# Kernel optimization log

Measured on AMD Instinct MI355X. Metric: run time of the kernel, lower is better.

The kernel has to match this reference:

```python
"""Hybrid bidirectional encoder trunk (2 layers), applied with shared weights to two request batches.

Each layer (post-norm, DeepNorm):  x <- LayerNorm(ALPHA * x + W_out( g_a * A(x) + g_r * R(x) ))
  one combined input projection of x gives: q/k/v for 3 dilated head groups, attention SiLU gate,
  recurrent-branch input, recurrent SiLU gate, and the two per-channel merge-gate logits.
  A: LongNet-style dilated sliding-window attention, head groups (window, dilation) = (128,1),(512,4),(2048,16),
     keys gathered by stride (residue classes), +-window/2 tokens each side, T5 relative bias (shared table),
     groups combined per head slot with weights proportional to their softmax denominators; SiLU gated; projected to D_MODEL.
  R: centred width-4 depthwise conv, then forward and backward RG-LRU scans (separate gates / Lambda), summed; SiLU gated;
     projected to D_MODEL.
Inputs : x_prompt (BATCH, SEQ, D_MODEL), x_sample (DEC_BATCH, DEC_SEQ, D_MODEL), weights.
Outputs: (y_prompt (BATCH, SEQ, D_MODEL), y_sample (DEC_BATCH, DEC_SEQ, D_MODEL)).
"""
import jax, jax.numpy as jnp
from jax import lax
import numpy as np

D_MODEL = 2048
BATCH = 1
SEQ = 8192
DEPTH = 2
DEC_BATCH = 2
DEC_SEQ = 16384

HEAD_DIM = 128
HEADS_PER_GROUP = 4
DILATED_GROUPS = ((128, 1), (512, 4), (2048, 16))
N_GROUPS = len(DILATED_GROUPS)
N_ATTN_HEADS = N_GROUPS * HEADS_PER_GROUP
D_ATTN = N_ATTN_HEADS * HEAD_DIM
D_ATTN_OUT = HEADS_PER_GROUP * HEAD_DIM
Q_BLOCK = 64
NEG_INF = -1e30
D_RNN = D_MODEL
N_RNN_BLOCKS = 16
RNN_BLOCK = D_RNN // N_RNN_BLOCKS
CONV_WIDTH = 4
CONV_LEFT = 2
LRU_C = 8.0
REL_BUCKETS = 32
REL_MAX_DIST = 1024
ALPHA = (2.0 * DEPTH) ** 0.25
BETA = (8.0 * DEPTH) ** -0.25
LN_EPS = 1e-5
SPLITS = (D_ATTN, 2 * D_ATTN, 3 * D_ATTN, 3 * D_ATTN + D_ATTN_OUT,
          3 * D_ATTN + D_ATTN_OUT + D_RNN, 3 * D_ATTN + D_ATTN_OUT + 2 * D_RNN)
N_IN = 3 * D_ATTN + D_ATTN_OUT + 2 * D_RNN + 2 * D_MODEL


def t5_bucket(rel):
    """T5 bidirectional relative-position bucket for integer offsets rel = key - query (numpy, static)."""
    nb = REL_BUCKETS // 2
    max_exact = nb // 2
    ret = (rel > 0).astype(np.int32) * nb
    n = np.abs(rel)
    large = max_exact + (np.log(np.maximum(n, max_exact) / max_exact)
                         / np.log(REL_MAX_DIST / max_exact) * (nb - max_exact)).astype(np.int32)
    large = np.minimum(large, nb - 1)
    return (ret + np.where(n < max_exact, n, large)).astype(np.int32)


def layer_norm(x, g, b):
    xf = x.astype(jnp.float32)
    mu = jnp.mean(xf, -1, keepdims=True)
    var = jnp.mean(jnp.square(xf - mu), -1, keepdims=True)
    return ((xf - mu) * lax.rsqrt(var + LN_EPS) * g + b).astype(x.dtype)


def banded_attention(q, k, v, bias_tab, half):
    """Sliding-window attention, |i-j| <= half, on sequences q,k,v: (N, L, H, E).
    bias_tab: (2*half+1, H) bias per offset. Returns o (N, L, H, E) f32 and lse (N, L, H) f32."""
    N, L, H, E = q.shape
    nb = -(-L // Q_BLOCK)
    Lp = nb * Q_BLOCK
    W = Q_BLOCK + 2 * half
    qb = jnp.pad(q, ((0, 0), (0, Lp - L), (0, 0), (0, 0))).reshape(N, nb, Q_BLOCK, H, E)
    pad_kv = ((0, 0), (half, Lp - L + half), (0, 0), (0, 0))
    idx = np.arange(nb)[:, None] * Q_BLOCK + np.arange(W)[None, :]
    kb = jnp.pad(k, pad_kv)[:, idx]
    vb = jnp.pad(v, pad_kv)[:, idx].astype(jnp.float32)
    off = np.arange(W)[None, :] - half - np.arange(Q_BLOCK)[:, None]
    kpos = idx - half
    valid = (np.abs(off) <= half)[None] & ((kpos >= 0) & (kpos < L))[:, None, :]
    bias = jnp.transpose(bias_tab[np.clip(off, -half, half) + half], (2, 0, 1)).astype(jnp.float32)
    s = jnp.einsum('nbqhe,nbkhe->nbhqk', qb, kb, preferred_element_type=jnp.float32) * (E ** -0.5)
    s = jnp.where(valid[None, :, None], s + bias[None, None], NEG_INF)
    m = jnp.max(s, -1, keepdims=True)
    p = jnp.exp(s - m)
    den = jnp.sum(p, -1, keepdims=True)
    o = jnp.einsum('nbhqk,nbkhe->nbqhe', p, vb) / jnp.transpose(den, (0, 1, 3, 2, 4))
    lse = jnp.transpose((m + jnp.log(den))[..., 0], (0, 1, 3, 2))
    return o.reshape(N, Lp, H, E)[:, :L], lse.reshape(N, Lp, H)[:, :L]


def dilated_attention(q, k, v, rel_bias):
    """q,k,v: (B, S, N_ATTN_HEADS, E). Returns (B, S, HEADS_PER_GROUP, E)."""
    B, S, _, E = q.shape
    outs, lses = [], []
    for g, (window, dil) in enumerate(DILATED_GROUPS):
        half = window // (2 * dil)
        L = S // dil
        hs = slice(g * HEADS_PER_GROUP, (g + 1) * HEADS_PER_GROUP)
        tab = rel_bias[t5_bucket(np.arange(-half, half + 1) * dil)][:, hs]

        def split(t):
            return t[:, :, hs].reshape(B, L, dil, HEADS_PER_GROUP, E).transpose(0, 2, 1, 3, 4) \
                .reshape(B * dil, L, HEADS_PER_GROUP, E)

        o, lse = banded_attention(split(q), split(k), split(v), tab, half)
        outs.append(o.reshape(B, dil, L, HEADS_PER_GROUP, E).transpose(0, 2, 1, 3, 4)
                    .reshape(B, S, HEADS_PER_GROUP, E))
        lses.append(lse.reshape(B, dil, L, HEADS_PER_GROUP).transpose(0, 2, 1, 3)
                    .reshape(B, S, HEADS_PER_GROUP))
    wts = jax.nn.softmax(jnp.stack(lses), axis=0)
    return jnp.sum(wts[..., None] * jnp.stack(outs), axis=0)


def _lin_combine(c1, c2):
    a1, b1 = c1
    a2, b2 = c2
    return a1 * a2, a2 * b1 + b2


def rglru(xc, w_gate, b_gate, lam, reverse):
    """RG-LRU over positions. xc: (B, S, D_RNN) f32; w_gate (2, NB, RB, RB); b_gate (2, NB, RB); lam (D_RNN,)."""
    B, S, _ = xc.shape
    xb = xc.reshape(B, S, N_RNN_BLOCKS, RNN_BLOCK)
    gates = jax.nn.sigmoid(jnp.einsum('bsnc,gncd->gbsnd', xb, w_gate.astype(jnp.float32))
                           + b_gate.astype(jnp.float32)[:, None, None])
    r = gates[0].reshape(B, S, D_RNN)
    i = gates[1].reshape(B, S, D_RNN)
    log_a = -LRU_C * r * jax.nn.softplus(-lam.astype(jnp.float32))
    a = jnp.exp(log_a)
    b = jnp.sqrt(-jnp.expm1(2.0 * log_a)) * (i * xc)
    _, h = lax.associative_scan(_lin_combine, (a, b), axis=1, reverse=reverse)
    return h


def encoder_layer(x, w_in, b_in, conv_w, conv_b, lru_w, lru_b, lru_lam,
                  w_attn_o, w_rnn_o, w_out, ln_g, ln_b, rel_bias):
    B, S, _ = x.shape
    z = x @ w_in + b_in
    q, k, v, ga, xr, gr, gm = jnp.split(z, SPLITS, axis=-1)
    hshape = (B, S, N_ATTN_HEADS, HEAD_DIM)
    oa = dilated_attention(q.reshape(hshape), k.reshape(hshape), v.reshape(hshape), rel_bias)
    ya = (oa.reshape(B, S, D_ATTN_OUT).astype(x.dtype) * jax.nn.silu(ga)) @ w_attn_o
    xp = jnp.pad(xr, ((0, 0), (CONV_LEFT, CONV_WIDTH - 1 - CONV_LEFT), (0, 0)))
    xc = conv_b + sum(xp[:, j:j + S] * conv_w[j] for j in range(CONV_WIDTH))
    xc = xc.astype(jnp.float32)
    h = rglru(xc, lru_w[0], lru_b[0], lru_lam[0], False) + rglru(xc, lru_w[1], lru_b[1], lru_lam[1], True)
    yr = (h.astype(x.dtype) * jax.nn.silu(gr)) @ w_rnn_o
    g = jax.nn.sigmoid(gm).reshape(B, S, 2, D_MODEL)
    out = (g[:, :, 0] * ya + g[:, :, 1] * yr) @ w_out
    return layer_norm(ALPHA * x + out, ln_g, ln_b)


def setup_inputs(seed: int = 0) -> dict:
    key = jax.random.key(seed)
    ks = jax.random.split(key, 16)
    f32 = jnp.float32
    x_prompt = jax.random.normal(ks[0], (BATCH, SEQ, D_MODEL), f32)
    x_sample = jax.random.normal(ks[1], (DEC_BATCH, DEC_SEQ, D_MODEL), f32)
    w_in = jax.random.normal(ks[2], (DEPTH, D_MODEL, N_IN), f32) * D_MODEL ** -0.5
    w_in = w_in.at[:, :, 2 * D_ATTN:3 * D_ATTN].multiply(BETA)
    b_in = 0.01 * jax.random.normal(ks[3], (DEPTH, N_IN), f32)
    conv_w = jax.random.normal(ks[4], (DEPTH, CONV_WIDTH, D_RNN), f32) * CONV_WIDTH ** -0.5
    conv_b = 0.01 * jax.random.normal(ks[5], (DEPTH, D_RNN), f32)
    lru_w = jax.random.normal(ks[6], (DEPTH, 2, 2, N_RNN_BLOCKS, RNN_BLOCK, RNN_BLOCK), f32) * RNN_BLOCK ** -0.5
    lru_b = 0.01 * jax.random.normal(ks[7], (DEPTH, 2, 2, N_RNN_BLOCKS, RNN_BLOCK), f32)
    a_c = jax.random.uniform(ks[8], (DEPTH, 2, D_RNN), f32, minval=0.9, maxval=0.999)
    s = a_c ** (1.0 / LRU_C)
    lru_lam = jnp.log(s) - jnp.log1p(-s)
    w_attn_o = jax.random.normal(ks[9], (DEPTH, D_ATTN_OUT, D_MODEL), f32) * (D_ATTN_OUT ** -0.5) * BETA
    w_rnn_o = jax.random.normal(ks[10], (DEPTH, D_RNN, D_MODEL), f32) * (D_RNN ** -0.5) * BETA
    w_out = jax.random.normal(ks[11], (DEPTH, D_MODEL, D_MODEL), f32) * (D_MODEL ** -0.5) * BETA
    ln_g = 1.0 + 0.02 * jax.random.normal(ks[12], (DEPTH, D_MODEL), f32)
    ln_b = 0.02 * jax.random.normal(ks[13], (DEPTH, D_MODEL), f32)
    rel_bias = 0.1 * jax.random.normal(ks[14], (REL_BUCKETS, N_ATTN_HEADS), f32)
    return {"x_prompt": x_prompt, "x_sample": x_sample, "w_in": w_in, "b_in": b_in,
            "conv_w": conv_w, "conv_b": conv_b, "lru_w": lru_w, "lru_b": lru_b, "lru_lam": lru_lam,
            "w_attn_o": w_attn_o, "w_rnn_o": w_rnn_o, "w_out": w_out,
            "ln_g": ln_g, "ln_b": ln_b, "rel_bias": rel_bias}


def trunk(x, w_in, b_in, conv_w, conv_b, lru_w, lru_b, lru_lam, w_attn_o, w_rnn_o, w_out, ln_g, ln_b, rel_bias):
    for l in range(DEPTH):
        x = encoder_layer(x, w_in[l], b_in[l], conv_w[l], conv_b[l], lru_w[l], lru_b[l], lru_lam[l],
                          w_attn_o[l], w_rnn_o[l], w_out[l], ln_g[l], ln_b[l], rel_bias)
    return x


def reference(x_prompt, x_sample, w_in, b_in, conv_w, conv_b, lru_w, lru_b, lru_lam,
              w_attn_o, w_rnn_o, w_out, ln_g, ln_b, rel_bias):
    y_prompt = trunk(x_prompt, w_in, b_in, conv_w, conv_b, lru_w, lru_b, lru_lam,
                     w_attn_o, w_rnn_o, w_out, ln_g, ln_b, rel_bias)
    y_sample = trunk(x_sample, w_in, b_in, conv_w, conv_b, lru_w, lru_b, lru_lam,
                     w_attn_o, w_rnn_o, w_out, ln_g, ln_b, rel_bias)
    return (y_prompt, y_sample)
```

## Files before the change

kernel.hip:

```cpp
#include <hip/hip_runtime.h>
#include <hip/hip_cooperative_groups.h>
#include <cstdio>
#include <cstdint>
namespace cg = cooperative_groups;

#define LAS __attribute__((address_space(3)))
typedef unsigned short bf16_t;
typedef short bf16x8 __attribute__((ext_vector_type(8)));
typedef short s16x4 __attribute__((ext_vector_type(4)));
typedef float f32x4 __attribute__((ext_vector_type(4)));
typedef float f32x2 __attribute__((ext_vector_type(2)));
typedef unsigned u32x4 __attribute__((ext_vector_type(4)));
typedef unsigned u32x2 __attribute__((ext_vector_type(2)));

constexpr int DM = 2048, NIN = 13312, NTOK = 40960;
constexpr int C_Q = 0, C_K = 1536, C_V = 3072, C_GA = 4608, C_XR = 5120, C_GR = 7168, C_GM = 9216;
constexpr int C_TA = 1536;
constexpr int C_M = C_XR;
constexpr float ALPHA = 1.4142135623730951f, LN_EPS = 1e-5f;
constexpr float LOG2E = 1.4426950408889634f, LN2 = 0.6931471805599453f;

constexpr size_t MiB = 1u << 20;
constexpr size_t WS_BIAS = 1 * MiB, WS_WIN = 2 * MiB, WS_WA = 106 * MiB, WS_WR = 110 * MiB, WS_WO = 126 * MiB, WS_LW = 142 * MiB,
                 WS_XB = 146 * MiB, WS_Z = 306 * MiB, WS_LSE = 722 * MiB, WS_AGG = 723 * MiB, WS_CARRY = 731 * MiB, WS_END = 735 * MiB;
constexpr int LDS_BYTES = 147456;

__device__ const unsigned char T5B[3][129] = {
{11,11,11,11,11,11,11,11,11,11,11,11,11,11,11,10,10,10,10,10,10,10,10,10,10,10,10,10,10,10,10,10,10,10,10,10,10,10,9,9,9,9,9,9,9,9,9,9,9,9,8,8,8,8,8,8,8,7,6,5,4,3,2,1,0,17,18,19,20,21,22,23,24,24,24,24,24,24,24,25,25,25,25,25,25,25,25,25,25,25,25,26,26,26,26,26,26,26,26,26,26,26,26,26,26,26,26,26,26,26,26,26,26,26,27,27,27,27,27,27,27,27,27,27,27,27,27,27,27},
{13,13,13,13,13,13,13,13,13,13,13,13,13,13,13,13,13,13,13,13,13,13,13,12,12,12,12,12,12,12,12,12,12,12,12,12,12,12,12,12,12,12,11,11,11,11,11,11,11,11,11,11,10,10,10,10,10,10,9,9,9,8,8,4,0,20,24,24,25,25,25,26,26,26,26,26,26,27,27,27,27,27,27,27,27,27,27,28,28,28,28,28,28,28,28,28,28,28,28,28,28,28,28,28,28,28,29,29,29,29,29,29,29,29,29,29,29,29,29,29,29,29,29,29,29,29,29,29,29},
{15,15,15,15,15,15,15,15,15,15,15,15,15,15,15,15,15,15,15,15,15,15,15,15,15,15,15,15,15,15,14,14,14,14,14,14,14,14,14,14,14,14,14,14,14,13,13,13,13,13,13,13,13,13,12,12,12,12,12,11,11,10,10,9,0,25,26,26,27,27,28,28,28,28,28,29,29,29,29,29,29,29,29,29,30,30,30,30,30,30,30,30,30,30,30,30,30,30,30,31,31,31,31,31,31,31,31,31,31,31,31,31,31,31,31,31,31,31,31,31,31,31,31,31,31,31,31,31,31}};

__device__ __forceinline__ unsigned cvt_pk_bf16(float lo, float hi) { unsigned r; asm volatile("v_cvt_pk_bf16_f32 %0, %1, %2" : "=v"(r) : "v"(lo), "v"(hi)); return r; }
__device__ __forceinline__ float bf_lo(unsigned u) { return __uint_as_float(u << 16); }
__device__ __forceinline__ float bf_hi(unsigned u) { return __uint_as_float(u & 0xffff0000u); }
__device__ __forceinline__ float bf1(bf16_t u) { return __uint_as_float(((unsigned)u) << 16); }
__device__ __forceinline__ float sigm(float x) { return __builtin_amdgcn_rcpf(1.0f + __expf(-x)); }
__device__ __forceinline__ float silu(float x) { return x * sigm(x); }

namespace pg8 {
constexpr int BM = 256, BK = 64, HALF = 128, HTB = HALF * BK * 2, STAGE_BYTES = 8 * HTB, NXCD = 8, WGM = 8;
__host__ __device__ __forceinline__ int lds_byte(int r, int c) { const int st = (r >> 4) * 2 + (c >> 5), rr = r & 15, cc = c & 31, ob = rr * 64 + cc * 2; return st * 1024 + (ob ^ (((ob >> 9) & 1) << 5)); }
__host__ __device__ __forceinline__ void stage_rc(int b, int& R, int& C) { const int st = b / 1024, sb = b % 1024, swz = sb ^ (((sb >> 9) & 1) << 5); R = (st >> 1) * 16 + swz / 64; C = (st & 1) * 32 + (swz % 64) / 2; }
__host__ __device__ __forceinline__ int perm32(int rho) { const int n = rho >> 4, i = rho & 15; return 8 * (i >> 2) + 4 * n + (i & 3); }

struct Unit { int pm, pn; };
struct Gemm { const bf16_t* A; const bf16_t* Bt; int M, N, K, lda; };

struct StaticOrder {
    int nM, nN, nwg, G, c;
    __host__ __device__ void init(int M, int N, int G_, int c_) { nM = M / BM; nN = N / BM; nwg = nM * nN; G = G_; c = c_; }
    __host__ __device__ bool next(int i, Unit& u) const {
        const long L = (long)i * G + c; if (L >= nwg) return false;
        int wgid = (int)L; { const int q = nwg / NXCD, r = nwg % NXCD, xcd = wgid % NXCD, off = wgid / NXCD; wgid = (xcd < r ? xcd * (q + 1) : r * (q + 1) + (xcd - r) * q) + off; }
        const int nig = WGM * nN, gid = wgid / nig, fm = gid * WGM, gsz = (nM - fm) < WGM ? (nM - fm) : WGM;
        u.pm = fm + ((wgid % nig) % gsz); u.pn = (wgid % nig) / gsz; return true;
    }
};

struct EpiIn {
    bf16_t* O; int ldc; const float* bias;
    __device__ __forceinline__ void operator()(const f32x4 (&acc)[2][2][4][2], const Unit& u, int wr, int wc, int fr, int fq) const {
        const int row0 = u.pm * BM + wr * 64 + fr; const int col0 = u.pn * BM + wc * 32 + 8 * fq;
        f32x4 bv[2][2];
#pragma unroll
        for (int bj = 0; bj < 2; ++bj)
#pragma unroll
            for (int n = 0; n < 2; ++n) bv[bj][n] = *(const f32x4*)(bias + col0 + bj * HALF + 4 * n);
#pragma unroll
        for (int ai = 0; ai < 2; ++ai)
#pragma unroll
            for (int m = 0; m < 4; ++m) { bf16_t* rowp = O + (size_t)(row0 + ai * HALF + m * 16) * ldc + col0;
#pragma unroll
                for (int bj = 0; bj < 2; ++bj) { const f32x4 v0 = acc[ai][bj][m][0] + bv[bj][0], v1 = acc[ai][bj][m][1] + bv[bj][1];
                    u32x4 w; w.x = cvt_pk_bf16(v0[0], v0[1]); w.y = cvt_pk_bf16(v0[2], v0[3]); w.z = cvt_pk_bf16(v1[0], v1[1]); w.w = cvt_pk_bf16(v1[2], v1[3]);
                    *(u32x4*)(rowp + bj * HALF) = w; } }
    }
};
struct EpiGateA {
    bf16_t* Z;
    __device__ __forceinline__ void operator()(const f32x4 (&acc)[2][2][4][2], const Unit& u, int wr, int wc, int fr, int fq) const {
        const int row0 = u.pm * BM + wr * 64 + fr; const int col0 = u.pn * BM + wc * 32 + 8 * fq;
#pragma unroll
        for (int ai = 0; ai < 2; ++ai)
#pragma unroll
            for (int m = 0; m < 4; ++m) { bf16_t* zr = Z + (size_t)(row0 + ai * HALF + m * 16) * NIN + col0;
#pragma unroll
                for (int bj = 0; bj < 2; ++bj) { const f32x4 v0 = acc[ai][bj][m][0], v1 = acc[ai][bj][m][1];
                    const u32x4 g = *(const u32x4*)(zr + C_GM + bj * HALF);
                    u32x4 w; w.x = cvt_pk_bf16(v0[0] * sigm(bf_lo(g.x)), v0[1] * sigm(bf_hi(g.x))); w.y = cvt_pk_bf16(v0[2] * sigm(bf_lo(g.y)), v0[3] * sigm(bf_hi(g.y)));
                    w.z = cvt_pk_bf16(v1[0] * sigm(bf_lo(g.z)), v1[1] * sigm(bf_hi(g.z))); w.w = cvt_pk_bf16(v1[2] * sigm(bf_lo(g.w)), v1[3] * sigm(bf_hi(g.w)));
                    *(u32x4*)(zr + C_TA + bj * HALF) = w; } }
    }
};
struct EpiGateR {
    bf16_t* Z;
    __device__ __forceinline__ void operator()(const f32x4 (&acc)[2][2][4][2], const Unit& u, int wr, int wc, int fr, int fq) const {
        const int row0 = u.pm * BM + wr * 64 + fr; const int col0 = u.pn * BM + wc * 32 + 8 * fq;
#pragma unroll
        for (int ai = 0; ai < 2; ++ai)
#pragma unroll
            for (int m = 0; m < 4; ++m) { bf16_t* zr = Z + (size_t)(row0 + ai * HALF + m * 16) * NIN + col0;
#pragma unroll
                for (int bj = 0; bj < 2; ++bj) { const f32x4 v0 = acc[ai][bj][m][0], v1 = acc[ai][bj][m][1];
                    const u32x4 g = *(const u32x4*)(zr + C_GM + DM + bj * HALF);
                    const u32x4 t = *(const u32x4*)(zr + C_TA + bj * HALF);
                    u32x4 w; w.x = cvt_pk_bf16(bf_lo(t.x) + v0[0] * sigm(bf_lo(g.x)), bf_hi(t.x) + v0[1] * sigm(bf_hi(g.x)));
                    w.y = cvt_pk_bf16(bf_lo(t.y) + v0[2] * sigm(bf_lo(g.y)), bf_hi(t.y) + v0[3] * sigm(bf_hi(g.y)));
                    w.z = cvt_pk_bf16(bf_lo(t.z) + v1[0] * sigm(bf_lo(g.z)), bf_hi(t.z) + v1[1] * sigm(bf_hi(g.z)));
                    w.w = cvt_pk_bf16(bf_lo(t.w) + v1[2] * sigm(bf_lo(g.w)), bf_hi(t.w) + v1[3] * sigm(bf_hi(g.w)));
                    *(u32x4*)(zr + C_M + bj * HALF) = w; } }
    }
};
struct EpiRes {
    const float* xin; float* out;
    __device__ __forceinline__ void operator()(const f32x4 (&acc)[2][2][4][2], const Unit& u, int wr, int wc, int fr, int fq) const {
        const int row0 = u.pm * BM + wr * 64 + fr; const int col0 = u.pn * BM + wc * 32 + 8 * fq;
#pragma unroll
        for (int ai = 0; ai < 2; ++ai)
#pragma unroll
            for (int m = 0; m < 4; ++m) { const size_t off = (size_t)(row0 + ai * HALF + m * 16) * DM + col0;
#pragma unroll
                for (int bj = 0; bj < 2; ++bj) {
                    const f32x4 x0 = *(const f32x4*)(xin + off + bj * HALF), x1 = *(const f32x4*)(xin + off + bj * HALF + 4);
                    const f32x4 o0 = x0 * ALPHA + acc[ai][bj][m][0], o1 = x1 * ALPHA + acc[ai][bj][m][1];
                    *(f32x4*)(out + off + bj * HALF) = o0; *(f32x4*)(out + off + bj * HALF + 4) = o1; } }
    }
};

template <class Epi>
__device__ __forceinline__ void gemm_phase(LAS unsigned char* lds, const Gemm g, const StaticOrder& S, const Epi& E) {
    int tid = threadIdx.x; asm volatile("" : "+v"(tid));
    const int wid = __builtin_amdgcn_readfirstlane(tid >> 6), lane = tid & 63, wr = wid >> 2, wc = wid & 3, fr = lane & 15, fq = lane >> 4;
    const int K = g.K, nt = K / BK, lda = g.lda;
    unsigned voffA[2], voffB[2];
#pragma unroll
    for (int i = 0; i < 2; ++i) { int R, C; stage_rc(tid * 16 + i * 8192, R, C); const int Rb = (R & ~31) + perm32(R & 31);
        voffA[i] = (unsigned)(R * lda + C) * 2u; voffB[i] = (unsigned)(Rb * K + C) * 2u; }
    const size_t kstep = (size_t)(BK * 2);
    const size_t hstepA = (size_t)HALF * lda * 2, hstepB = (size_t)HALF * K * 2;
    const size_t tstepA = 2 * hstepA, tstepB = 2 * hstepB;
    const unsigned ldsw = (unsigned)wid * 1024u;
    const int aoff = lds_byte(wr * 64 + fr, fq * 8), boff = lds_byte(wc * 32 + fr, fq * 8);
#define PG8_SA(b, h) (((b) * 2 + (h)) * HTB)
#define PG8_SB(b, h) ((4 + (b) * 2 + (h)) * HTB)
#define PG8_STAGE(bufoff, gbase, voff) do { _Pragma("unroll") for (int _i = 0; _i < 2; ++_i) \
        __builtin_amdgcn_global_load_lds((const unsigned*)((const char*)(gbase) + (voff)[_i]), (LAS unsigned*)(lds + (bufoff) + ldsw + _i * 8192), 16, 0, 0); } while (0)
#define PG8_LDA(dst, b, h) do { _Pragma("unroll") for (int m = 0; m < 4; ++m) _Pragma("unroll") for (int k = 0; k < 2; ++k) dst[m][k] = *(const LAS bf16x8*)(lds + PG8_SA(b, h) + aoff + m * 2048 + k * 1024); } while (0)
#define PG8_LDB(dst, b, h) do { _Pragma("unroll") for (int n = 0; n < 2; ++n) _Pragma("unroll") for (int k = 0; k < 2; ++k) dst[n][k] = *(const LAS bf16x8*)(lds + PG8_SB(b, h) + boff + n * 2048 + k * 1024); } while (0)
#define PG8_MMA(ai, bj, At, Bt) do { __builtin_amdgcn_s_setprio(1); _Pragma("unroll") for (int m = 0; m < 4; ++m) _Pragma("unroll") for (int n = 0; n < 2; ++n) _Pragma("unroll") for (int k = 0; k < 2; ++k) \
        acc[ai][bj][m][n] = __builtin_amdgcn_mfma_f32_16x16x32_bf16(Bt[n][k], At[m][k], acc[ai][bj][m][n], 0, 0, 0); __builtin_amdgcn_s_setprio(0); } while (0)
#define PG8_WAIT_V(n) asm volatile("s_waitcnt vmcnt(" #n ")" ::: "memory")
#define PG8_WAIT_L(n) asm volatile("s_waitcnt lgkmcnt(" #n ")" ::: "memory")
#define PG8_BAR __builtin_amdgcn_s_barrier()
#define PG8_SCHED __builtin_amdgcn_sched_barrier(0)
    Unit cur, nxt; int ui = 0;
    if (!S.next(0, cur)) return;
    f32x4 acc[2][2][4][2];
#pragma unroll
    for (int a = 0; a < 2; ++a)
#pragma unroll
        for (int b = 0; b < 2; ++b)
#pragma unroll
            for (int m = 0; m < 4; ++m)
#pragma unroll
                for (int n = 0; n < 2; ++n) acc[a][b][m][n] = (f32x4){0.f, 0.f, 0.f, 0.f};
    bf16x8 At[4][2], B0[2][2], B1[2][2];
    const char* cA = (const char*)g.A + (size_t)cur.pm * tstepA; const char* cB = (const char*)g.Bt + (size_t)cur.pn * tstepB;
    PG8_STAGE(PG8_SB(0, 0), cB, voffB); PG8_STAGE(PG8_SB(0, 1), cB + hstepB, voffB); PG8_STAGE(PG8_SA(0, 0), cA, voffA); PG8_STAGE(PG8_SA(0, 1), cA + hstepA, voffA);
    if (wr == 1) PG8_BAR;
    PG8_WAIT_V(2); PG8_BAR;
    PG8_STAGE(PG8_SB(1, 0), cB + kstep, voffB); PG8_STAGE(PG8_SA(1, 0), cA + kstep, voffA); PG8_STAGE(PG8_SB(1, 1), cB + hstepB + kstep, voffB);
    PG8_WAIT_V(6); PG8_BAR;
    for (;;) {
        const bool has_next = S.next(ui + 1, nxt);
        const char* nA = has_next ? (const char*)g.A + (size_t)nxt.pm * tstepA : cA; const char* nB = has_next ? (const char*)g.Bt + (size_t)nxt.pn * tstepB : cB;
        for (int t = 0; t < nt; t += 2) {
// ... 140 lines not shown
    const int h = lane >> 4, dc = lane & 15;
    for (int row = gw; row < S; row += NGW) {
        bf16_t* zr = Z + (size_t)row * NIN;
        const float l0 = lse[(size_t)row * 12 + h], l1 = lse[(size_t)row * 12 + 4 + h], l2 = lse[(size_t)row * 12 + 8 + h];
        const float m = fmaxf(l0, fmaxf(l1, l2));
        float e0 = __expf(l0 - m), e1 = __expf(l1 - m), e2 = __expf(l2 - m); const float inv = 1.0f / (e0 + e1 + e2); e0 *= inv; e1 *= inv; e2 *= inv;
        const u32x4 a = *(const u32x4*)(zr + (0 + h) * 128 + dc * 8), b = *(const u32x4*)(zr + (4 + h) * 128 + dc * 8), c = *(const u32x4*)(zr + (8 + h) * 128 + dc * 8);
        const u32x4 ga = *(const u32x4*)(zr + C_GA + h * 128 + dc * 8);
        u32x4 o;
#define CMB(f) o.f = cvt_pk_bf16((e0 * bf_lo(a.f) + e1 * bf_lo(b.f) + e2 * bf_lo(c.f)) * silu(bf_lo(ga.f)), (e0 * bf_hi(a.f) + e1 * bf_hi(b.f) + e2 * bf_hi(c.f)) * silu(bf_hi(ga.f)))
        CMB(x); CMB(y); CMB(z); CMB(w);
#undef CMB
        *(u32x4*)(zr + C_GA + h * 128 + dc * 8) = o;
    }
}

constexpr int XCF_STRIDE = 132, LDS_XCF = 0, LDS_XCB = 64 * XCF_STRIDE * 4, LDS_CW = LDS_XCB + 64 * KVS;
__device__ __forceinline__ float sigm2(float x) { return __builtin_amdgcn_rcpf(1.0f + __builtin_amdgcn_exp2f(x * -LOG2E)); }
template <int PASS>
__device__ __forceinline__ void lru_phase(LAS unsigned char* lds, bf16_t* Z, int S, const float* convw, const float* convb, const bf16_t* LWt, const float* lrub, const float* lam,
                                          f32x2* __restrict__ AGG, const float* __restrict__ CARRY, int bid, int G) {
    int tid = threadIdx.x; asm volatile("" : "+v"(tid));
    const int lane = tid & 63, w = __builtin_amdgcn_readfirstlane(tid >> 6), l15 = lane & 15, quad = lane >> 4;
    LAS float* xcf = (LAS float*)(lds + LDS_XCF);
    LAS float* cw = (LAS float*)(lds + LDS_CW);
    const int nb16 = G >> 4, n = bid & 15, cfirst = bid >> 4, NC = S >> 6;
    if (cfirst >= nb16) return;
    const int chl = 16 * w + l15, ch = n * 128 + chl;
    for (int i = tid; i < 5 * 128; i += 512) { const int j = i >> 7, ci = i & 127; cw[i] = (j < 4) ? convw[j * DM + n * 128 + ci] : convb[n * 128 + ci]; }
    bf16x8 bw[2][2][4]; float br[2], bi[2], k8[2];
#pragma unroll
    for (int dir = 0; dir < 2; ++dir) {
#pragma unroll
        for (int gt = 0; gt < 2; ++gt)
#pragma unroll
            for (int ks = 0; ks < 4; ++ks) bw[dir][gt][ks] = *(const bf16x8*)(LWt + ((size_t)(((dir * 2 + gt) * 16 + n) * 128 + chl)) * 128 + ks * 32 + quad * 8);
        br[dir] = lrub[((dir * 2 + 0) * 16 + n) * 128 + chl]; bi[dir] = lrub[((dir * 2 + 1) * 16 + n) * 128 + chl];
        k8[dir] = -8.0f * LOG2E * log1pf(__expf(-lam[dir * DM + ch]));
    }
    __syncthreads();
    for (int c = cfirst; c < NC; c += nb16) {
        const int t0 = c * 64;
#pragma unroll
        for (int k = 0; k < 2; ++k) { const int item = tid + 512 * k, tt = item >> 4, cc = item & 15;
            f32x4 x0 = *(const LAS f32x4*)(cw + 4 * 128 + cc * 8), x1 = *(const LAS f32x4*)(cw + 4 * 128 + cc * 8 + 4);
#pragma unroll
            for (int j = 0; j < 4; ++j) { const int row = t0 + tt + j - 2;
                if (row >= 0 && row < S) { const u32x4 x = *(const u32x4*)(Z + (size_t)row * NIN + C_XR + n * 128 + cc * 8);
                    const f32x4 w0 = *(const LAS f32x4*)(cw + j * 128 + cc * 8), w1 = *(const LAS f32x4*)(cw + j * 128 + cc * 8 + 4);
                    x0[0] += bf_lo(x.x) * w0[0]; x0[1] += bf_hi(x.x) * w0[1]; x0[2] += bf_lo(x.y) * w0[2]; x0[3] += bf_hi(x.y) * w0[3];
                    x1[0] += bf_lo(x.z) * w1[0]; x1[1] += bf_hi(x.z) * w1[1]; x1[2] += bf_lo(x.w) * w1[2]; x1[3] += bf_hi(x.w) * w1[3]; } }
            *(LAS f32x4*)(xcf + tt * XCF_STRIDE + cc * 8) = x0; *(LAS f32x4*)(xcf + tt * XCF_STRIDE + cc * 8 + 4) = x1;
            u32x4 pk; pk.x = cvt_pk_bf16(x0[0], x0[1]); pk.y = cvt_pk_bf16(x0[2], x0[3]); pk.z = cvt_pk_bf16(x1[0], x1[1]); pk.w = cvt_pk_bf16(x1[2], x1[3]);
            *(LAS u32x4*)(lds + LDS_XCB + tt * KVS + cc * 16) = pk; }
        __syncthreads();
        float hsum[4][4];
#pragma unroll
        for (int dir = 0; dir < 2; ++dir) {
            f32x4 ga[2][4];
#pragma unroll
            for (int mt = 0; mt < 4; ++mt) { ga[0][mt] = (f32x4){0.f, 0.f, 0.f, 0.f}; ga[1][mt] = (f32x4){0.f, 0.f, 0.f, 0.f};
#pragma unroll
                for (int ks = 0; ks < 4; ++ks) { const bf16x8 a = *(const LAS bf16x8*)(lds + LDS_XCB + (16 * mt + l15) * KVS + ks * 64 + quad * 16);
                    ga[0][mt] = __builtin_amdgcn_mfma_f32_16x16x32_bf16(a, bw[dir][0][ks], ga[0][mt], 0, 0, 0);
                    ga[1][mt] = __builtin_amdgcn_mfma_f32_16x16x32_bf16(a, bw[dir][1][ks], ga[1][mt], 0, 0, 0); } }
            float av[4][4], bv[4][4];
#pragma unroll
            for (int mt = 0; mt < 4; ++mt)
#pragma unroll
                for (int i = 0; i < 4; ++i) { const float rg = sigm2(ga[0][mt][i] + br[dir]), ig = sigm2(ga[1][mt][i] + bi[dir]);
                    const float xcv = xcf[(16 * mt + 4 * quad + i) * XCF_STRIDE + chl];
                    const float av_ = __builtin_amdgcn_exp2f(k8[dir] * rg);
                    av[mt][i] = av_; bv[mt][i] = __builtin_amdgcn_sqrtf(fmaxf(1.0f - av_ * av_, 0.f)) * (ig * xcv); }
            float H = 0.f, Ptot = 1.f;
            if (PASS == 1) H = CARRY[(size_t)(c * 2 + dir) * DM + ch];
            if (dir == 0) {
#pragma unroll
                for (int mt = 0; mt < 4; ++mt) {
                    float As = av[mt][0] * av[mt][1] * av[mt][2] * av[mt][3];
                    float Bs = ((bv[mt][0] * av[mt][1] + bv[mt][1]) * av[mt][2] + bv[mt][2]) * av[mt][3] + bv[mt][3];
                    float Ap = __shfl_up(As, 16), Bp = __shfl_up(Bs, 16); if (quad >= 1) { Bs = As * Bp + Bs; As = Ap * As; }
                    Ap = __shfl_up(As, 32); Bp = __shfl_up(Bs, 32); if (quad >= 2) { Bs = As * Bp + Bs; As = Ap * As; }
                    float Ae = __shfl_up(As, 16), Be = __shfl_up(Bs, 16); if (quad == 0) { Ae = 1.f; Be = 0.f; }
                    const float At = __shfl(As, 48 + l15), Bt = __shfl(Bs, 48 + l15);
                    float h = Ae * H + Be; H = At * H + Bt; Ptot *= At;
#pragma unroll
                    for (int i = 0; i < 4; ++i) { h = av[mt][i] * h + bv[mt][i]; hsum[mt][i] = h; }
                }
            } else {
#pragma unroll
                for (int mt = 3; mt >= 0; --mt) {
                    float As = av[mt][3] * av[mt][2] * av[mt][1] * av[mt][0];
                    float Bs = ((bv[mt][3] * av[mt][2] + bv[mt][2]) * av[mt][1] + bv[mt][1]) * av[mt][0] + bv[mt][0];
                    float Ap = __shfl_down(As, 16), Bp = __shfl_down(Bs, 16); if (quad <= 2) { Bs = As * Bp + Bs; As = Ap * As; }
                    Ap = __shfl_down(As, 32); Bp = __shfl_down(Bs, 32); if (quad <= 1) { Bs = As * Bp + Bs; As = Ap * As; }
                    float Ae = __shfl_down(As, 16), Be = __shfl_down(Bs, 16); if (quad == 3) { Ae = 1.f; Be = 0.f; }
                    const float At = __shfl(As, l15), Bt = __shfl(Bs, l15);
                    float h = Ae * H + Be; H = At * H + Bt; Ptot *= At;
#pragma unroll
                    for (int i = 3; i >= 0; --i) { h = av[mt][i] * h + bv[mt][i]; hsum[mt][i] += h; }
                }
            }
            if (PASS == 0) { if (quad == 0) AGG[(size_t)(c * 2 + dir) * DM + ch] = (f32x2){Ptot, H}; }
        }
        if (PASS == 1) {
            __syncthreads();
#pragma unroll
            for (int mt = 0; mt < 4; ++mt)
#pragma unroll
                for (int i = 0; i < 4; ++i) xcf[(16 * mt + 4 * quad + i) * XCF_STRIDE + chl] = hsum[mt][i];
            __syncthreads();
#pragma unroll
            for (int k = 0; k < 2; ++k) { const int item = tid + 512 * k, tt = item >> 4, cc = item & 15;
                const f32x4 h0 = *(const LAS f32x4*)(xcf + tt * XCF_STRIDE + cc * 8), h1 = *(const LAS f32x4*)(xcf + tt * XCF_STRIDE + cc * 8 + 4);
                bf16_t* p = Z + (size_t)(t0 + tt) * NIN + C_GR + n * 128 + cc * 8;
                const u32x4 g = *(const u32x4*)p;
                u32x4 o; o.x = cvt_pk_bf16(h0[0] * silu(bf_lo(g.x)), h0[1] * silu(bf_hi(g.x))); o.y = cvt_pk_bf16(h0[2] * silu(bf_lo(g.y)), h0[3] * silu(bf_hi(g.y)));
                o.z = cvt_pk_bf16(h1[0] * silu(bf_lo(g.z)), h1[1] * silu(bf_hi(g.z))); o.w = cvt_pk_bf16(h1[2] * silu(bf_lo(g.w)), h1[3] * silu(bf_hi(g.w)));
                *(u32x4*)p = o; }
        }
        __syncthreads();
    }
}

__device__ __forceinline__ void carry_phase(LAS unsigned char* lds, const f32x2* __restrict__ AGG, float* __restrict__ CARRY, int S, int bid, int G) {
    int tid = threadIdx.x; asm volatile("" : "+v"(tid));
    const int NC = S >> 6, SEG = NC >> 4, seg = tid >> 5, cl = tid & 31;
    LAS f32x2* sagg = (LAS f32x2*)lds;
    for (int cb = bid; cb < (2 * DM) / 32; cb += G) {
        const int chain = cb * 32 + cl, dir = chain >> 11, ch = chain & (DM - 1);
        float Ae[16], Be[16]; float A = 1.f, B = 0.f;
#pragma unroll
        for (int k = 0; k < 16; ++k) { Ae[k] = A; Be[k] = B;
            if (k < SEG) { const int p = seg * SEG + k, c = dir ? (NC - 1 - p) : p; const f32x2 ab = AGG[(size_t)(c * 2 + dir) * DM + ch]; B = ab.x * B + ab.y; A = ab.x * A; } }
        sagg[seg * 32 + cl] = (f32x2){A, B};
        __syncthreads();
        float h = 0.f;
        for (int s2 = 0; s2 < seg; ++s2) { const f32x2 ab = sagg[s2 * 32 + cl]; h = ab.x * h + ab.y; }
#pragma unroll
        for (int k = 0; k < 16; ++k) if (k < SEG) { const int p = seg * SEG + k, c = dir ? (NC - 1 - p) : p; CARRY[(size_t)(c * 2 + dir) * DM + ch] = Ae[k] * h + Be[k]; }
        __syncthreads();
    }
}

__device__ __forceinline__ void ln_phase(float* io, bf16_t* xb, int S, const float* lng, const float* lnb, int bid, int G) {
    int tid = threadIdx.x; asm volatile("" : "+v"(tid));
    const int lane = tid & 63, gw = bid * 8 + (tid >> 6), NGW = G * 8;
    f32x4 gv[8], bv[8];
#pragma unroll
    for (int j = 0; j < 8; ++j) { gv[j] = ((const f32x4*)lng)[lane + 64 * j]; bv[j] = ((const f32x4*)lnb)[lane + 64 * j]; }
    for (int row = gw; row < S; row += NGW) {
        f32x4* p = (f32x4*)(io + (size_t)row * DM);
        f32x4 v[8]; float s = 0.f;
#pragma unroll
        for (int j = 0; j < 8; ++j) { v[j] = p[lane + 64 * j]; s += (v[j][0] + v[j][1]) + (v[j][2] + v[j][3]); }
#pragma unroll
        for (int o = 1; o < 64; o <<= 1) s += __shfl_xor(s, o);
        const float mean = s * (1.0f / DM); float q = 0.f;
#pragma unroll
        for (int j = 0; j < 8; ++j) { v[j] = v[j] - mean; q += (v[j][0] * v[j][0] + v[j][1] * v[j][1]) + (v[j][2] * v[j][2] + v[j][3] * v[j][3]); }
#pragma unroll
        for (int o = 1; o < 64; o <<= 1) q += __shfl_xor(q, o);
        const float rstd = 1.0f / sqrtf(q * (1.0f / DM) + LN_EPS);
// ... 60 lines not shown
            XB_SPIN(xb_ld(&bar[XB_XGEN(b.x)]) == gen, bar);
            __builtin_amdgcn_fence(__ATOMIC_ACQUIRE, "agent");
            asm volatile("s_waitcnt vmcnt(0)" ::: "memory");
        }
    }
    __syncthreads();
}

struct Args { const float* in[15]; float* out; unsigned char* ws; };

__global__ void __launch_bounds__(512, 2) fwd_kernel(Args a) {
    extern __shared__ __attribute__((aligned(16))) unsigned char lds_raw[];
    LAS unsigned char* lds = (LAS unsigned char*)lds_raw;
    cg::grid_group grid = cg::this_grid();
    const int tid = threadIdx.x, lane = tid & 63, wave = __builtin_amdgcn_readfirstlane(tid >> 6);
    const int G = gridDim.x, bid = blockIdx.x;
    const int gw = bid * 8 + wave, NGW = G * 8;
    unsigned char* ws = a.ws;
    float* biasTab = (float*)(ws + WS_BIAS);
    bf16_t* WIN = (bf16_t*)(ws + WS_WIN); bf16_t* WA = (bf16_t*)(ws + WS_WA); bf16_t* WR = (bf16_t*)(ws + WS_WR); bf16_t* WO = (bf16_t*)(ws + WS_WO); bf16_t* LW = (bf16_t*)(ws + WS_LW);
    bf16_t* XB = (bf16_t*)(ws + WS_XB); bf16_t* Z = (bf16_t*)(ws + WS_Z);
    float* LSE = (float*)(ws + WS_LSE); f32x2* AGG = (f32x2*)(ws + WS_AGG); float* CARRY = (float*)(ws + WS_CARRY);

    unsigned* barw = (unsigned*)ws;
    volatile LAS unsigned* bst = (volatile LAS unsigned*)(lds + LDS_BYTES - 64);
    if (bid == 0) { for (int i = tid; i < XCD_BAR_WORDS; i += 512) __hip_atomic_store(barw + i, 0u, __ATOMIC_RELAXED, __HIP_MEMORY_SCOPE_AGENT); }
    if (tid == 0) { bst[0] = 0u; bst[1] = 0u; }
    {
        LAS float* scr = (LAS float*)(lds + wave * 16384);
        constexpr int I_IN = (DM / 64) * (NIN / 32), I_A = (512 / 64) * (DM / 32), I_R = (DM / 64) * (DM / 32), I_L = 2 * 4;
        constexpr int NITEMS = 2 * I_IN + 2 * I_A + 4 * I_R + 128 * I_L;
        for (int it = gw; it < NITEMS; it += NGW) {
            int r = it;
            if (r < 2 * I_IN) { const int l = r / I_IN; p0_transpose_item(a.in[2] + (size_t)l * DM * NIN, DM, NIN, WIN + (size_t)l * NIN * DM, scr, r % I_IN, lane); continue; } r -= 2 * I_IN;
            if (r < 2 * I_A) { const int l = r / I_A; p0_transpose_item(a.in[9] + (size_t)l * 512 * DM, 512, DM, WA + (size_t)l * DM * 512, scr, r % I_A, lane); continue; } r -= 2 * I_A;
            if (r < 2 * I_R) { const int l = r / I_R; p0_transpose_item(a.in[10] + (size_t)l * DM * DM, DM, DM, WR + (size_t)l * DM * DM, scr, r % I_R, lane); continue; } r -= 2 * I_R;
            if (r < 2 * I_R) { const int l = r / I_R; p0_transpose_item(a.in[11] + (size_t)l * DM * DM, DM, DM, WO + (size_t)l * DM * DM, scr, r % I_R, lane); continue; } r -= 2 * I_R;
            { const int mtx = r / I_L; p0_transpose_item(a.in[6] + (size_t)mtx * 16384, 128, 128, LW + (size_t)mtx * 16384, scr, r % I_L, lane); }
        }
        const int gt = bid * 512 + tid, GT = G * 512;
        for (int i = gt; i < NTOK * (DM / 8); i += GT) {
            const size_t e = (size_t)i * 8; const float* src = (e < (size_t)8192 * DM) ? (a.in[0] + e) : (a.in[1] + (e - (size_t)8192 * DM));
            const f32x4 x0 = *(const f32x4*)src, x1 = *(const f32x4*)(src + 4);
            u32x4 o; o.x = cvt_pk_bf16(x0[0], x0[1]); o.y = cvt_pk_bf16(x0[2], x0[3]); o.z = cvt_pk_bf16(x1[0], x1[1]); o.w = cvt_pk_bf16(x1[2], x1[3]);
            *(u32x4*)(XB + e) = o;
        }
        for (int i = gt; i < 12 * 129; i += GT) { const int hd = i / 129, k = i % 129; biasTab[i] = a.in[14][(int)T5B[hd >> 2][k] * 12 + hd] * LOG2E; }
    }
    __threadfence();
    grid.sync();
    const XcdBarrier xbar = xcd_barrier_post(barw, bst);

#pragma nounroll
    for (int step = 0; step < 6; ++step) {
        const int l = step / 3, b = step - 3 * l;
        const int S = (b == 0) ? 8192 : 16384; const int rowoff = (b == 0) ? 0 : 8192 + (b - 1) * 16384;
        float* outb = a.out + (size_t)rowoff * DM;
        { pg8::Gemm g{XB + (size_t)rowoff * DM, WIN + (size_t)l * NIN * DM, S, NIN, DM, DM}; pg8::StaticOrder so; so.init(S, NIN, G, bid);
          pg8::EpiIn E{Z, NIN, a.in[3] + (size_t)l * NIN}; pg8::gemm_phase<pg8::EpiIn>(lds, g, so, E); }
        xcd_barrier(xbar);
        attn_phase(lds, Z, S, LSE, biasTab, bid, G);
        lru_phase<0>(lds, Z, S, a.in[4] + (size_t)l * 4 * DM, a.in[5] + (size_t)l * DM, LW + (size_t)l * 64 * 16384, a.in[7] + (size_t)l * 64 * 128, a.in[8] + (size_t)l * 2 * DM, AGG, CARRY, bid, G);
        xcd_barrier(xbar);
        carry_phase(lds, AGG, CARRY, S, bid, G);
        xcd_barrier(xbar);
        lru_phase<1>(lds, Z, S, a.in[4] + (size_t)l * 4 * DM, a.in[5] + (size_t)l * DM, LW + (size_t)l * 64 * 16384, a.in[7] + (size_t)l * 64 * 128, a.in[8] + (size_t)l * 2 * DM, AGG, CARRY, bid, G);
        combine_phase(Z, S, LSE, bid, G);
        xcd_barrier(xbar);
        { pg8::Gemm g{Z + C_GA, WA + (size_t)l * DM * 512, S, DM, 512, NIN}; pg8::StaticOrder so; so.init(S, DM, G, bid);
          pg8::EpiGateA E{Z}; pg8::gemm_phase<pg8::EpiGateA>(lds, g, so, E); }
        { pg8::Gemm g{Z + C_GR, WR + (size_t)l * DM * DM, S, DM, DM, NIN}; pg8::StaticOrder so; so.init(S, DM, G, bid);
          pg8::EpiGateR E{Z}; pg8::gemm_phase<pg8::EpiGateR>(lds, g, so, E); }
        xcd_barrier(xbar);
        { const float* xin = (l == 0) ? ((b == 0) ? a.in[0] : a.in[1] + (size_t)(b - 1) * 16384 * DM) : outb;
          pg8::Gemm g{Z + C_M, WO + (size_t)l * DM * DM, S, DM, DM, NIN}; pg8::StaticOrder so; so.init(S, DM, G, bid);
          pg8::EpiRes E{xin, outb}; pg8::gemm_phase<pg8::EpiRes>(lds, g, so, E); }
        xcd_barrier(xbar);
        ln_phase(outb, (l == 0) ? (XB + (size_t)rowoff * DM) : (bf16_t*)nullptr, S, a.in[12] + (size_t)l * DM, a.in[13] + (size_t)l * DM, bid, G);
    }
}

extern "C" void kernel_launch(void* const* d_in, const int* in_sizes, int n_in, void* d_out, int out_size, void* d_ws, size_t ws_size, hipStream_t stream) {
    static int grid = 0;
    if (grid == 0) {
        if (n_in != 15 || out_size != NTOK * DM || ws_size < WS_END) { fprintf(stderr, "kernel_launch: unexpected shapes (n_in %d out %d ws %zu)\n", n_in, out_size, ws_size); grid = -1; return; }
        int dev = 0, cus = 0, per_cu = 0;
        (void)hipGetDevice(&dev);
        (void)hipDeviceGetAttribute(&cus, hipDeviceAttributeMultiprocessorCount, dev);
        (void)hipFuncSetAttribute((const void*)fwd_kernel, hipFuncAttributeMaxDynamicSharedMemorySize, LDS_BYTES);
        (void)hipOccupancyMaxActiveBlocksPerMultiprocessor(&per_cu, (const void*)fwd_kernel, 512, LDS_BYTES);
        if (per_cu < 1) per_cu = 1;
        grid = cus * per_cu;
    }
    if (grid < 0) return;
    Args a{};
    for (int i = 0; i < 15; ++i) a.in[i] = (const float*)d_in[i];
    a.out = (float*)d_out; a.ws = (unsigned char*)d_ws;
    void* args[] = {&a};
    hipError_t e = hipLaunchCooperativeKernel((const void*)fwd_kernel, dim3(grid), dim3(512), args, LDS_BYTES, stream);
    if (e != hipSuccess) fprintf(stderr, "cooperative launch failed: %s (grid %d)\n", hipGetErrorString(e), grid);
}
```

Measured before the change: 8.188 ms.

## Batch prompt and first sample sequence into one step; restructure LRU chunk scan

Processes the prompt and the first decoder sequence together as one 24576-row step, so each layer runs four steps instead of six. The GEMM, combine and layernorm phases run over the merged rows, while attention and the LRU run per sequence with offset buffers. The workspace is enlarged to hold the larger Z, LSE, AGG and CARRY buffers. This cuts grid barriers and GEMM tail inefficiency at the cost of a larger working set. The LRU scan is also changed so each lane owns 16 contiguous timesteps, using a permuted LDS layout and a single cross-lane combine instead of four.

```diff
diff --git a/kernel.hip b/kernel.hip
--- a/kernel.hip
+++ b/kernel.hip
@@ -22,7 +22,7 @@
 
 constexpr size_t MiB = 1u << 20;
 constexpr size_t WS_BIAS = 1 * MiB, WS_WIN = 2 * MiB, WS_WA = 106 * MiB, WS_WR = 110 * MiB, WS_WO = 126 * MiB, WS_LW = 142 * MiB,
-                 WS_XB = 146 * MiB, WS_Z = 306 * MiB, WS_LSE = 722 * MiB, WS_AGG = 723 * MiB, WS_CARRY = 731 * MiB, WS_END = 735 * MiB;
+                 WS_XB = 146 * MiB, WS_Z = 306 * MiB, WS_LSE = 930 * MiB, WS_AGG = 932 * MiB, WS_CARRY = 944 * MiB, WS_END = 950 * MiB;
 constexpr int LDS_BYTES = 147456;
 
 __device__ const unsigned char T5B[3][129] = {
@@ -112,16 +112,17 @@
     }
 };
 struct EpiRes {
-    const float* xin; float* out;
+    const float* xinA; const float* xinB; int split; float* out;
     __device__ __forceinline__ void operator()(const f32x4 (&acc)[2][2][4][2], const Unit& u, int wr, int wc, int fr, int fq) const {
         const int row0 = u.pm * BM + wr * 64 + fr; const int col0 = u.pn * BM + wc * 32 + 8 * fq;
+        const float* xb_ = (u.pm * BM < split) ? xinA : xinB - (size_t)split * DM;
 #pragma unroll
         for (int ai = 0; ai < 2; ++ai)
 #pragma unroll
             for (int m = 0; m < 4; ++m) { const size_t off = (size_t)(row0 + ai * HALF + m * 16) * DM + col0;
 #pragma unroll
                 for (int bj = 0; bj < 2; ++bj) {
-                    const f32x4 x0 = *(const f32x4*)(xin + off + bj * HALF), x1 = *(const f32x4*)(xin + off + bj * HALF + 4);
+                    const f32x4 x0 = *(const f32x4*)(xb_ + off + bj * HALF), x1 = *(const f32x4*)(xb_ + off + bj * HALF + 4);
                     const f32x4 o0 = x0 * ALPHA + acc[ai][bj][m][0], o1 = x1 * ALPHA + acc[ai][bj][m][1];
                     *(f32x4*)(out + off + bj * HALF) = o0; *(f32x4*)(out + off + bj * HALF + 4) = o1; } }
     }
@@ -368,7 +369,7 @@
                     x1[0] += bf_lo(x.z) * w1[0]; x1[1] += bf_hi(x.z) * w1[1]; x1[2] += bf_lo(x.w) * w1[2]; x1[3] += bf_hi(x.w) * w1[3]; } }
             *(LAS f32x4*)(xcf + tt * XCF_STRIDE + cc * 8) = x0; *(LAS f32x4*)(xcf + tt * XCF_STRIDE + cc * 8 + 4) = x1;
             u32x4 pk; pk.x = cvt_pk_bf16(x0[0], x0[1]); pk.y = cvt_pk_bf16(x0[2], x0[3]); pk.z = cvt_pk_bf16(x1[0], x1[1]); pk.w = cvt_pk_bf16(x1[2], x1[3]);
-            *(LAS u32x4*)(lds + LDS_XCB + tt * KVS + cc * 16) = pk; }
+            *(LAS u32x4*)(lds + LDS_XCB + (16 * ((tt >> 2) & 3) + 4 * (tt >> 4) + (tt & 3)) * KVS + cc * 16) = pk; }
         __syncthreads();
         float hsum[4][4];
 #pragma unroll
@@ -385,37 +386,41 @@
             for (int mt = 0; mt < 4; ++mt)
 #pragma unroll
                 for (int i = 0; i < 4; ++i) { const float rg = sigm2(ga[0][mt][i] + br[dir]), ig = sigm2(ga[1][mt][i] + bi[dir]);
-                    const float xcv = xcf[(16 * mt + 4 * quad + i) * XCF_STRIDE + chl];
+                    const float xcv = xcf[(16 * quad + 4 * mt + i) * XCF_STRIDE + chl];
                     const float av_ = __builtin_amdgcn_exp2f(k8[dir] * rg);
                     av[mt][i] = av_; bv[mt][i] = __builtin_amdgcn_sqrtf(fmaxf(1.0f - av_ * av_, 0.f)) * (ig * xcv); }
             float H = 0.f, Ptot = 1.f;
             if (PASS == 1) H = CARRY[(size_t)(c * 2 + dir) * DM + ch];
             if (dir == 0) {
-#pragma unroll
-                for (int mt = 0; mt < 4; ++mt) {
-                    float As = av[mt][0] * av[mt][1] * av[mt][2] * av[mt][3];
-                    float Bs = ((bv[mt][0] * av[mt][1] + bv[mt][1]) * av[mt][2] + bv[mt][2]) * av[mt][3] + bv[mt][3];
-                    float Ap = __shfl_up(As, 16), Bp = __shfl_up(Bs, 16); if (quad >= 1) { Bs = As * Bp + Bs; As = Ap * As; }
-                    Ap = __shfl_up(As, 32); Bp = __shfl_up(Bs, 32); if (quad >= 2) { Bs = As * Bp + Bs; As = Ap * As; }
-                    float Ae = __shfl_up(As, 16), Be = __shfl_up(Bs, 16); if (quad == 0) { Ae = 1.f; Be = 0.f; }
-                    const float At = __shfl(As, 48 + l15), Bt = __shfl(Bs, 48 + l15);
-                    float h = Ae * H + Be; H = At * H + Bt; Ptot *= At;
+                float As = 1.f, Bs = 0.f;
+#pragma unroll
+                for (int mt = 0; mt < 4; ++mt)
+#pragma unroll
+                    for (int i = 0; i < 4; ++i) { Bs = av[mt][i] * Bs + bv[mt][i]; As *= av[mt][i]; }
+                float Ap = __shfl_up(As, 16), Bp = __shfl_up(Bs, 16); if (quad >= 1) { Bs = As * Bp + Bs; As = Ap * As; }
+                Ap = __shfl_up(As, 32); Bp = __shfl_up(Bs, 32); if (quad >= 2) { Bs = As * Bp + Bs; As = Ap * As; }
+                float Ae = __shfl_up(As, 16), Be = __shfl_up(Bs, 16); if (quad == 0) { Ae = 1.f; Be = 0.f; }
+                const float At = __shfl(As, 48 + l15), Bt = __shfl(Bs, 48 + l15);
+                float h = Ae * H + Be; H = At * H + Bt; Ptot = At;
+#pragma unroll
+                for (int mt = 0; mt < 4; ++mt)
 #pragma unroll
                     for (int i = 0; i < 4; ++i) { h = av[mt][i] * h + bv[mt][i]; hsum[mt][i] = h; }
-                }
             } else {
-#pragma unroll
-                for (int mt = 3; mt >= 0; --mt) {
-                    float As = av[mt][3] * av[mt][2] * av[mt][1] * av[mt][0];
-                    float Bs = ((bv[mt][3] * av[mt][2] + bv[mt][2]) * av[mt][1] + bv[mt][1]) * av[mt][0] + bv[mt][0];
-                    float Ap = __shfl_down(As, 16), Bp = __shfl_down(Bs, 16); if (quad <= 2) { Bs = As * Bp + Bs; As = Ap * As; }
-                    Ap = __shfl_down(As, 32); Bp = __shfl_down(Bs, 32); if (quad <= 1) { Bs = As * Bp + Bs; As = Ap * As; }
-                    float Ae = __shfl_down(As, 16), Be = __shfl_down(Bs, 16); if (quad == 3) { Ae = 1.f; Be = 0.f; }
-                    const float At = __shfl(As, l15), Bt = __shfl(Bs, l15);
-                    float h = Ae * H + Be; H = At * H + Bt; Ptot *= At;
+                float As = 1.f, Bs = 0.f;
+#pragma unroll
+                for (int mt = 3; mt >= 0; --mt)
+#pragma unroll
+                    for (int i = 3; i >= 0; --i) { Bs = av[mt][i] * Bs + bv[mt][i]; As *= av[mt][i]; }
+                float Ap = __shfl_down(As, 16), Bp = __shfl_down(Bs, 16); if (quad <= 2) { Bs = As * Bp + Bs; As = Ap * As; }
+                Ap = __shfl_down(As, 32); Bp = __shfl_down(Bs, 32); if (quad <= 1) { Bs = As * Bp + Bs; As = Ap * As; }
+                float Ae = __shfl_down(As, 16), Be = __shfl_down(Bs, 16); if (quad == 3) { Ae = 1.f; Be = 0.f; }
+                const float At = __shfl(As, l15), Bt = __shfl(Bs, l15);
+                float h = Ae * H + Be; H = At * H + Bt; Ptot = At;
+#pragma unroll
+                for (int mt = 3; mt >= 0; --mt)
 #pragma unroll
                     for (int i = 3; i >= 0; --i) { h = av[mt][i] * h + bv[mt][i]; hsum[mt][i] += h; }
-                }
             }
             if (PASS == 0) { if (quad == 0) AGG[(size_t)(c * 2 + dir) * DM + ch] = (f32x2){Ptot, H}; }
         }
@@ -424,7 +429,7 @@
 #pragma unroll
             for (int mt = 0; mt < 4; ++mt)
 #pragma unroll
-                for (int i = 0; i < 4; ++i) xcf[(16 * mt + 4 * quad + i) * XCF_STRIDE + chl] = hsum[mt][i];
+                for (int i = 0; i < 4; ++i) xcf[(16 * quad + 4 * mt + i) * XCF_STRIDE + chl] = hsum[mt][i];
             __syncthreads();
 #pragma unroll
             for (int k = 0; k < 2; ++k) { const int item = tid + 512 * k, tt = item >> 4, cc = item & 15;
@@ -591,31 +596,43 @@
     const XcdBarrier xbar = xcd_barrier_post(barw, bst);
 
 #pragma nounroll
-    for (int step = 0; step < 6; ++step) {
-        const int l = step / 3, b = step - 3 * l;
-        const int S = (b == 0) ? 8192 : 16384; const int rowoff = (b == 0) ? 0 : 8192 + (b - 1) * 16384;
+    for (int step = 0; step < 4; ++step) {
+        const int l = step >> 1, bb = step & 1;
+        const int SR = bb ? 16384 : 24576, rowoff = bb ? 24576 : 0, nseq = bb ? 1 : 2;
         float* outb = a.out + (size_t)rowoff * DM;
-        { pg8::Gemm g{XB + (size_t)rowoff * DM, WIN + (size_t)l * NIN * DM, S, NIN, DM, DM}; pg8::StaticOrder so; so.init(S, NIN, G, bid);
+        const float* convw = a.in[4] + (size_t)l * 4 * DM; const float* convb = a.in[5] + (size_t)l * DM; const bf16_t* LWl = LW + (size_t)l * 64 * 16384;
+        const float* lrub = a.in[7] + (size_t)l * 64 * 128; const float* lam = a.in[8] + (size_t)l * 2 * DM;
+        { pg8::Gemm g{XB + (size_t)rowoff * DM, WIN + (size_t)l * NIN * DM, SR, NIN, DM, DM}; pg8::StaticOrder so; so.init(SR, NIN, G, bid);
           pg8::EpiIn E{Z, NIN, a.in[3] + (size_t)l * NIN}; pg8::gemm_phase<pg8::EpiIn>(lds, g, so, E); }
         xcd_barrier(xbar);
-        attn_phase(lds, Z, S, LSE, biasTab, bid, G);
-        lru_phase<0>(lds, Z, S, a.in[4] + (size_t)l * 4 * DM, a.in[5] + (size_t)l * DM, LW + (size_t)l * 64 * 16384, a.in[7] + (size_t)l * 64 * 128, a.in[8] + (size_t)l * 2 * DM, AGG, CARRY, bid, G);
+#pragma nounroll
+        for (int sq = 0; sq < nseq; ++sq) { const int so_ = (sq == 0) ? 0 : 8192, S = (bb == 0 && sq == 0) ? 8192 : 16384;
+            attn_phase(lds, Z + (size_t)so_ * NIN, S, LSE + (size_t)so_ * 12, biasTab, bid, G); }
+#pragma nounroll
+        for (int sq = 0; sq < nseq; ++sq) { const int so_ = (sq == 0) ? 0 : 8192, S = (bb == 0 && sq == 0) ? 8192 : 16384;
+            lru_phase<0>(lds, Z + (size_t)so_ * NIN, S, convw, convb, LWl, lrub, lam, AGG + (size_t)(so_ >> 6) * 2 * DM, CARRY + (size_t)(so_ >> 6) * 2 * DM, bid, G); }
         xcd_barrier(xbar);
-        carry_phase(lds, AGG, CARRY, S, bid, G);
+#pragma nounroll
+        for (int sq = 0; sq < nseq; ++sq) { const int so_ = (sq == 0) ? 0 : 8192, S = (bb == 0 && sq == 0) ? 8192 : 16384;
+            carry_phase(lds, AGG + (size_t)(so_ >> 6) * 2 * DM, CARRY + (size_t)(so_ >> 6) * 2 * DM, S, (bid + 128 * sq) % G, G); }
         xcd_barrier(xbar);
-        lru_phase<1>(lds, Z, S, a.in[4] + (size_t)l * 4 * DM, a.in[5] + (size_t)l * DM, LW + (size_t)l * 64 * 16384, a.in[7] + (size_t)l * 64 * 128, a.in[8] + (size_t)l * 2 * DM, AGG, CARRY, bid, G);
-        combine_phase(Z, S, LSE, bid, G);
+#pragma nounroll
+        for (int sq = 0; sq < nseq; ++sq) { const int so_ = (sq == 0) ? 0 : 8192, S = (bb == 0 && sq == 0) ? 8192 : 16384;
+            lru_phase<1>(lds, Z + (size_t)so_ * NIN, S, convw, convb, LWl, lrub, lam, AGG + (size_t)(so_ >> 6) * 2 * DM, CARRY + (size_t)(so_ >> 6) * 2 * DM, bid, G); }
+        combine_phase(Z, SR, LSE, bid, G);
         xcd_barrier(xbar);
-        { pg8::Gemm g{Z + C_GA, WA + (size_t)l * DM * 512, S, DM, 512, NIN}; pg8::StaticOrder so; so.init(S, DM, G, bid);
+        { pg8::Gemm g{Z + C_GA, WA + (size_t)l * DM * 512, SR, DM, 512, NIN}; pg8::StaticOrder so; so.init(SR, DM, G, bid);
           pg8::EpiGateA E{Z}; pg8::gemm_phase<pg8::EpiGateA>(lds, g, so, E); }
-        { pg8::Gemm g{Z + C_GR, WR + (size_t)l * DM * DM, S, DM, DM, NIN}; pg8::StaticOrder so; so.init(S, DM, G, bid);
+        { pg8::Gemm g{Z + C_GR, WR + (size_t)l * DM * DM, SR, DM, DM, NIN}; pg8::StaticOrder so; so.init(SR, DM, G, bid);
           pg8::EpiGateR E{Z}; pg8::gemm_phase<pg8::EpiGateR>(lds, g, so, E); }
         xcd_barrier(xbar);
-        { const float* xin = (l == 0) ? ((b == 0) ? a.in[0] : a.in[1] + (size_t)(b - 1) * 16384 * DM) : outb;
-          pg8::Gemm g{Z + C_M, WO + (size_t)l * DM * DM, S, DM, DM, NIN}; pg8::StaticOrder so; so.init(S, DM, G, bid);
-          pg8::EpiRes E{xin, outb}; pg8::gemm_phase<pg8::EpiRes>(lds, g, so, E); }
+        { const float* xA = (l == 0) ? (bb ? a.in[1] + (size_t)16384 * DM : a.in[0]) : outb;
+          const float* xB = (l == 0) ? a.in[1] : outb + (size_t)8192 * DM;
+          const int split = bb ? SR : 8192;
+          pg8::Gemm g{Z + C_M, WO + (size_t)l * DM * DM, SR, DM, DM, NIN}; pg8::StaticOrder so; so.init(SR, DM, G, bid);
+          pg8::EpiRes E{xA, xB, split, outb}; pg8::gemm_phase<pg8::EpiRes>(lds, g, so, E); }
         xcd_barrier(xbar);
-        ln_phase(outb, (l == 0) ? (XB + (size_t)rowoff * DM) : (bf16_t*)nullptr, S, a.in[12] + (size_t)l * DM, a.in[13] + (size_t)l * DM, bid, G);
+        ln_phase(outb, (l == 0) ? (XB + (size_t)rowoff * DM) : (bf16_t*)nullptr, SR, a.in[12] + (size_t)l * DM, a.in[13] + (size_t)l * DM, bid, G);
     }
 }
 
```

After: 8.115 ms. No clear change (-0.9%).
